# Optimization experiments

Measured on AMD Instinct MI355X. Metric: run time of the kernel, lower is better.

## Reference

```python
"""Hybrid Griffin-style decoder trunk: DEPTH layers, each = (adaLN-modulated pre-RMSNorm ->
parallel RG-LRU branch + stick-breaking attention branch, merged by per-channel sigmoid gates,
one output projection) followed by (adaLN-modulated pre-RMSNorm -> gated MLP with causal
depthwise conv between up-projection and activation).

Inputs:  x (BATCH, SEQ, D_MODEL) float32, c (BATCH, D_MODEL) float32, per-layer parameters
         stacked along a leading DEPTH axis.
Output:  (BATCH, SEQ, D_MODEL)
"""
import math
import jax, jax.numpy as jnp
from jax import lax
import numpy as np

D_MODEL = 1024
BATCH = 4
SEQ = 8192
DEPTH = 2

D_RNN = D_MODEL
RNN_HEADS = 8
RNN_BLOCK = D_RNN // RNN_HEADS
RNN_CONV = 4
RG_C = 8.0
ATT_HEADS = 8
HEAD_DIM = 128
ATT_WIDTH = ATT_HEADS * HEAD_DIM
Q_BLOCK = 128
D_FF = 3 * D_MODEL
FFN_CONV = 3
EPS = 1e-6
IN_SPLITS = (D_RNN, D_RNN, ATT_WIDTH, ATT_WIDTH, ATT_WIDTH, D_MODEL, D_MODEL)
D_IN = sum(IN_SPLITS)


def rmsnorm(x, g):
    x32 = x.astype(jnp.float32)
    y = x32 * lax.rsqrt(jnp.mean(x32 * x32, axis=-1, keepdims=True) + EPS)
    return (y * g.astype(jnp.float32)).astype(x.dtype)


def causal_dwconv(x, w, b):
    k_w = w.shape[0]
    s = x.shape[1]
    xp = jnp.pad(x, ((0, 0), (k_w - 1, 0), (0, 0)))
    out = b + w[0] * xp[:, 0:s]
    for k in range(1, k_w):
        out = out + w[k] * xp[:, k:k + s]
    return out


def rg_lru(x, wa, ba, wx, bx, lam):
    b_, s_, c_ = x.shape
    xh = x.reshape(b_, s_, RNN_HEADS, RNN_BLOCK)
    r = jax.nn.sigmoid(jnp.einsum('bshi,hij->bshj', xh, wa).reshape(b_, s_, c_) + ba)
    i = jax.nn.sigmoid(jnp.einsum('bshi,hij->bshj', xh, wx).reshape(b_, s_, c_) + bx)
    log_a = -RG_C * r.astype(jnp.float32) * jax.nn.softplus(-lam.astype(jnp.float32))
    a = jnp.exp(log_a)
    mult = jnp.sqrt(-jnp.expm1(2.0 * log_a))
    u = mult * (i * x).astype(jnp.float32)

    def step(h, inp):
        a_t, u_t = inp
        h = a_t * h + u_t
        return h, h

    h0 = jnp.zeros((b_, c_), jnp.float32)
    _, hs = lax.scan(step, h0, (jnp.swapaxes(a, 0, 1), jnp.swapaxes(u, 0, 1)))
    return jnp.swapaxes(hs, 0, 1).astype(x.dtype)


def head_rmsnorm(x, g):
    return rmsnorm(x, g)


def stick_breaking_attention(q, k, v):
    b_, s_, h_, d_ = q.shape
    nb = s_ // Q_BLOCK
    scale = 1.0 / math.sqrt(d_)
    kh = jnp.transpose(k, (0, 2, 1, 3))
    vh = jnp.transpose(v, (0, 2, 1, 3))
    qb = jnp.transpose(q.reshape(b_, nb, Q_BLOCK, h_, d_), (1, 0, 3, 2, 4))
    key_pos = jnp.arange(s_)

    def one_block(args):
        q_blk, blk = args
        q_pos = blk * Q_BLOCK + jnp.arange(Q_BLOCK)
        mask = key_pos[None, :] < q_pos[:, None]
        z = jnp.einsum('bhqd,bhkd->bhqk', q_blk, kh).astype(jnp.float32) * scale
        log_beta = jax.nn.log_sigmoid(z)
        log_1mb = jnp.where(mask, log_beta - z, 0.0)
        suffix = lax.cumsum(log_1mb, axis=3, reverse=True) - log_1mb
        attn = jnp.where(mask, jnp.exp(log_beta + suffix), 0.0)
        return jnp.einsum('bhqk,bhkd->bhqd', attn.astype(v.dtype), vh)

    out = lax.map(one_block, (qb, jnp.arange(nb)))
    return jnp.transpose(out, (1, 0, 3, 2, 4)).reshape(b_, s_, h_ * d_)


def setup_inputs(seed: int = 0) -> dict:
    key = jax.random.key(seed)
    ks = jax.random.split(key, 24)
    n = jax.random.normal
    L, D = DEPTH, D_MODEL
    u = jax.random.uniform(ks[10], (L, D_RNN), minval=0.9, maxval=0.999)
    a0 = u ** (1.0 / RG_C)
    lam = jnp.log(a0) - jnp.log1p(-a0)
    return {
        "x": n(ks[0], (BATCH, SEQ, D), jnp.float32),
        "c": n(ks[1], (BATCH, D), jnp.float32),
        "ada_w": n(ks[2], (L, D, 6 * D), jnp.float32) * (0.5 * D ** -0.5),
        "ada_b": n(ks[3], (L, 6 * D), jnp.float32) * 0.01,
        "norm1_g": 1.0 + 0.05 * n(ks[4], (L, D), jnp.float32),
        "w_in": n(ks[5], (L, D, D_IN), jnp.float32) * D ** -0.5,
        "conv_w": n(ks[6], (L, RNN_CONV, D_RNN), jnp.float32) * RNN_CONV ** -0.5,
        "conv_b": n(ks[7], (L, D_RNN), jnp.float32) * 0.01,
        "rg_wa": n(ks[8], (L, RNN_HEADS, RNN_BLOCK, RNN_BLOCK), jnp.float32) * RNN_BLOCK ** -0.5,
        "rg_ba": n(ks[9], (L, D_RNN), jnp.float32) * 0.01,
        "rg_wx": n(ks[11], (L, RNN_HEADS, RNN_BLOCK, RNN_BLOCK), jnp.float32) * RNN_BLOCK ** -0.5,
        "rg_bx": n(ks[12], (L, D_RNN), jnp.float32) * 0.01,
        "rg_lambda": lam.astype(jnp.float32),
        "q_norm_g": 1.0 + 0.05 * n(ks[13], (L, HEAD_DIM), jnp.float32),
        "k_norm_g": 1.0 + 0.05 * n(ks[14], (L, HEAD_DIM), jnp.float32),
        "w_out": n(ks[15], (L, D, D), jnp.float32) * D ** -0.5,
        "norm2_g": 1.0 + 0.05 * n(ks[16], (L, D), jnp.float32),
        "ffn_up": n(ks[17], (L, D, 2 * D_FF), jnp.float32) * D ** -0.5,
        "ffn_conv_w": n(ks[18], (L, FFN_CONV, 2 * D_FF), jnp.float32) * FFN_CONV ** -0.5,
        "ffn_conv_b": n(ks[19], (L, 2 * D_FF), jnp.float32) * 0.01,
        "ffn_down": n(ks[20], (L, D_FF, D), jnp.float32) * D_FF ** -0.5,
    }


def reference(x, c, ada_w, ada_b, norm1_g, w_in, conv_w, conv_b, rg_wa, rg_ba, rg_wx, rg_bx,
              rg_lambda, q_norm_g, k_norm_g, w_out, norm2_g, ffn_up, ffn_conv_w, ffn_conv_b,
              ffn_down):
    b_, s_, d_ = x.shape
    cuts = np.cumsum(IN_SPLITS)[:-1].tolist()
    for l in range(DEPTH):
        mod = c @ ada_w[l] + ada_b[l]
        sh1, sc1, gt1, sh2, sc2, gt2 = [m[:, None, :] for m in jnp.split(mod, 6, axis=-1)]

        h = rmsnorm(x, norm1_g[l]) * (1.0 + sc1) + sh1
        p = h @ w_in[l]
        xr, yr, q, k, v, ga, gb = jnp.split(p, cuts, axis=-1)

        xr = causal_dwconv(xr, conv_w[l], conv_b[l])
        y_a = rg_lru(xr, rg_wa[l], rg_ba[l], rg_wx[l], rg_bx[l], rg_lambda[l]) * jax.nn.gelu(yr)

        q = head_rmsnorm(q.reshape(b_, s_, ATT_HEADS, HEAD_DIM), q_norm_g[l])
        k = head_rmsnorm(k.reshape(b_, s_, ATT_HEADS, HEAD_DIM), k_norm_g[l])
        v = v.reshape(b_, s_, ATT_HEADS, HEAD_DIM)
        y_b = stick_breaking_attention(q, k, v)

        mix = jax.nn.sigmoid(ga) * y_a + jax.nn.sigmoid(gb) * y_b
        x = x + gt1 * (mix @ w_out[l])

        h2 = rmsnorm(x, norm2_g[l]) * (1.0 + sc2) + sh2
        up = causal_dwconv(h2 @ ffn_up[l], ffn_conv_w[l], ffn_conv_b[l])
        g_ff, v_ff = jnp.split(up, 2, axis=-1)
        x = x + gt2 * ((jax.nn.gelu(g_ff) * v_ff) @ ffn_down[l])
    return x
```

## Files before the change

kernel.hip:

```cpp
#include <hip/hip_runtime.h>
#include <hip/hip_cooperative_groups.h>
#include <cstdio>
#include <cstdint>
namespace cg = cooperative_groups;
__device__ __forceinline__ int opaque_tid(int wv) { int t; asm volatile("v_mbcnt_lo_u32_b32 %0, -1, 0\n\tv_mbcnt_hi_u32_b32 %0, -1, %0" : "=v"(t)); return t | (wv << 6); }
__device__ __forceinline__ int opaque_bid() { int t = blockIdx.x; asm volatile("" : "+s"(t)); return t; }
namespace pg8 {
#define PG8_LAS __attribute__((address_space(3)))
typedef unsigned short bf16_t;
typedef short bf16x8 __attribute__((ext_vector_type(8)));
typedef float f32x4 __attribute__((ext_vector_type(4)));
typedef unsigned u32x4 __attribute__((ext_vector_type(4)));
constexpr int BM = 256, BK = 64, HALF = 128, HTB = HALF * BK * 2  , STAGE_BYTES = 8 * HTB, NXCD = 8, WGM = 8;

__host__ __device__ __forceinline__ int lds_byte(int r, int c) { const int st = (r >> 4) * 2 + (c >> 5), rr = r & 15, cc = c & 31, ob = rr * 64 + cc * 2; return st * 1024 + (ob ^ (((ob >> 9) & 1) << 5)); }
__host__ __device__ __forceinline__ void stage_rc(int b, int& R, int& C) { const int st = b / 1024, sb = b % 1024, swz = sb ^ (((sb >> 9) & 1) << 5); R = (st >> 1) * 16 + swz / 64; C = (st & 1) * 32 + (swz % 64) / 2; }
__host__ __device__ __forceinline__ int perm32(int rho) { const int n = rho >> 4, i = rho & 15; return 8 * (i >> 2) + 4 * n + (i & 3); }

struct Unit { int pm, pn; };
struct Gemm { const bf16_t* A; const bf16_t* Bt; int M, N, K; };

struct StaticOrder {
    int nM, nN, nwg, G, c;
    __host__ __device__ void init(int M, int N, int G_, int c_) { nM = M / BM; nN = N / BM; nwg = nM * nN; G = G_; c = c_; }
// ... 224 lines not shown
#define XB_XGEN(j)  (2304 + 64 * (j))
#define XB_TOP      3328
#define XB_TOPGEN   3392
#define XCD_BAR_WORDS 3456
#define XB_SPIN_CAP (1u << 22)
__device__ __forceinline__ unsigned xb_ld(unsigned* p)              { return __hip_atomic_load(p, __ATOMIC_RELAXED, __HIP_MEMORY_SCOPE_AGENT); }
__device__ __forceinline__ unsigned xb_add(unsigned* p, unsigned v) { return __hip_atomic_fetch_add(p, v, __ATOMIC_RELAXED, __HIP_MEMORY_SCOPE_AGENT); }
__device__ __forceinline__ unsigned xb_xcc_id() { return (unsigned)__builtin_amdgcn_s_getreg((3 << 11) | 20) & 0xFu; }
#define XB_SPIN(cond, bar) do { unsigned _sp = 0; while (cond) { __builtin_amdgcn_s_sleep(1); \
    if ((++_sp & 255u) == 0u) { if (xb_ld(&(bar)[XB_TMO])) break; if (_sp > XB_SPIN_CAP) { atomicAdd(&(bar)[XB_TMO], 1u); break; } } } } while (0)
struct XcdBarrier { unsigned* bar; unsigned x; volatile LAS unsigned* st; };
__device__ __forceinline__ XcdBarrier xcd_barrier_post(unsigned* bar, volatile LAS unsigned* st) {
    XcdBarrier b; b.bar = bar; b.x = xb_xcc_id(); b.st = st;
    if (threadIdx.x == 0) (void)xb_add(&bar[XB_XCNT(b.x)], 1u);
    return b;
}
__device__ __forceinline__ void xcd_barrier_complete(unsigned* bar, unsigned x, unsigned& nloc, unsigned& nx) {
    const unsigned G = gridDim.x * gridDim.y * gridDim.z;
    unsigned sum, cnt, mine, sp = 0u;
    for (;;) {
        sum = 0u; cnt = 0u; mine = 0u;
#pragma unroll
        for (unsigned j = 0; j < 16; ++j) { const unsigned c = xb_ld(&bar[XB_XCNT(j)]); sum += c; cnt += (c > 0u) ? 1u : 0u; mine = (j == x) ? c : mine; }
        if (sum == G) break;
        __builtin_amdgcn_s_sleep(1);
        if ((++sp & 255u) == 0u) { if (xb_ld(&bar[XB_TMO])) break; if (sp > XB_SPIN_CAP) { atomicAdd(&bar[XB_TMO], 1u); break; } }
    }
    nloc = mine > 0u ? mine : 1u; nx = cnt > 0u ? cnt : 1u;
}
__device__ __forceinline__ void xcd_barrier(const XcdBarrier& b, const int wv) {
    asm volatile("s_waitcnt vmcnt(0)" ::: "memory");
    __syncthreads();
    if (opaque_tid(wv) == 0) {
        unsigned* bar = b.bar;
        __builtin_amdgcn_s_waitcnt(0);
        unsigned nloc = b.st[0], nx = b.st[1];
        if (nloc == 0u) { xcd_barrier_complete(bar, b.x, nloc, nx); b.st[0] = nloc; b.st[1] = nx; }
        const unsigned old = xb_add(&bar[XB_XSUB(b.x)], 1u);
        const unsigned gen = old / nloc;
        if (old + 1u == (gen + 1u) * nloc) {
            __builtin_amdgcn_fence(__ATOMIC_RELEASE, "agent");
            asm volatile("s_waitcnt vmcnt(0)" ::: "memory");
            const unsigned og = xb_add(&bar[XB_TOP], 1u);
            const unsigned tg = og / nx;
            if (og + 1u == (tg + 1u) * nx) xb_add(&bar[XB_TOPGEN], 1u);
            else XB_SPIN(xb_ld(&bar[XB_TOPGEN]) == tg, bar);
            __builtin_amdgcn_fence(__ATOMIC_ACQUIRE, "agent");
            xb_add(&bar[XB_XGEN(b.x)], 1u);
            asm volatile("s_waitcnt vmcnt(0)" ::: "memory");
        } else {
            XB_SPIN(xb_ld(&bar[XB_XGEN(b.x)]) == gen, bar);
            __builtin_amdgcn_fence(__ATOMIC_ACQUIRE, "agent");
            asm volatile("s_waitcnt vmcnt(0)" ::: "memory");
        }
    }
    __syncthreads();
}

__device__ __forceinline__ float dpp_shr1(float x) { return __builtin_bit_cast(float, __builtin_amdgcn_update_dpp(0, __builtin_bit_cast(int, x), 0x111, 0xf, 0xf, false)); }
struct EpiConvAct {
    static constexpr bool PERM = true, AFTER_DRAIN = false;
    bf16_t* act; bf16_t* halo; const float* cw; const float* cb;
    __device__ __forceinline__ void operator()(const f32x4 (&acc)[2][2][4][2], const pg8::Unit& u, int wr, int wc, int fr, int fq) const {
        const int tb = u.pm * 256 + 128 * wr, c0 = u.pn * 128 + wc * 32 + 8 * fq;
        bf16_t* hp = halo + (size_t)(tb >> 7) * 4 * DFF2;
#pragma unroll
        for (int n = 0; n < 2; ++n) {
            const int c = c0 + 4 * n;
            const f32x4 bg = *(const f32x4*)(cb + c), bv = *(const f32x4*)(cb + DFF + c);
            const f32x4 wg0 = *(const f32x4*)(cw + c), wg1 = *(const f32x4*)(cw + DFF2 + c), wg2 = *(const f32x4*)(cw + 2 * DFF2 + c);
            const f32x4 wv0 = *(const f32x4*)(cw + DFF + c), wv1 = *(const f32x4*)(cw + DFF2 + DFF + c), wv2 = *(const f32x4*)(cw + 2 * DFF2 + DFF + c);
            f32x4 pg6, pg7, pv6, pv7;
#pragma unroll
            for (int j = 0; j < 4; ++j) { pg6[j] = dpp_shr1(acc[1][0][2][n][j]); pg7[j] = dpp_shr1(acc[1][0][3][n][j]); pv6[j] = dpp_shr1(acc[1][1][2][n][j]); pv7[j] = dpp_shr1(acc[1][1][3][n][j]); }
#pragma unroll
            for (int q = 0; q < 8; ++q) {
                const f32x4 g = acc[q >> 2][0][q & 3][n], v = acc[q >> 2][1][q & 3][n];
                const f32x4 g1 = q >= 1 ? acc[(q - 1 + 8) % 8 >> 2][0][(q - 1 + 8) % 8 & 3][n] : pg7, g2 = q >= 2 ? acc[(q - 2 + 8) % 8 >> 2][0][(q - 2 + 8) % 8 & 3][n] : (q == 1 ? pg7 : pg6);
                const f32x4 v1 = q >= 1 ? acc[(q - 1 + 8) % 8 >> 2][1][(q - 1 + 8) % 8 & 3][n] : pv7, v2 = q >= 2 ? acc[(q - 2 + 8) % 8 >> 2][1][(q - 2 + 8) % 8 & 3][n] : (q == 1 ? pv7 : pv6);
                const f32x4 g1e = q == 0 ? pg7 : g1, g2e = q == 0 ? pg6 : g2, v1e = q == 0 ? pv7 : v1, v2e = q == 0 ? pv6 : v2;
                float o[4];
#pragma unroll
                for (int j = 0; j < 4; ++j) { const float cg = bg[j] + wg0[j] * g2e[j] + wg1[j] * g1e[j] + wg2[j] * g[j]; const float cv = bv[j] + wv0[j] * v2e[j] + wv1[j] * v1e[j] + wv2[j] * v[j]; o[j] = gelu_tanh(cg) * cv; }
                if (fr > 0 || q >= 2) { u32x2 w; w.x = pk2(o[0], o[1]); w.y = pk2(o[2], o[3]); *(u32x2*)(act + (size_t)(tb + 8 * fr + q) * DFF + c) = w; }
                if ((fr == 0 && q < 2) || (fr == 15 && q >= 6)) { const int r = q < 2 ? q : q - 4; u32x2 wgp, wvp; wgp.x = pk2(g[0], g[1]); wgp.y = pk2(g[2], g[3]); wvp.x = pk2(v[0], v[1]); wvp.y = pk2(v[2], v[3]);
                    *(u32x2*)(hp + (size_t)r * DFF2 + c) = wgp; *(u32x2*)(hp + (size_t)r * DFF2 + DFF + c) = wvp; }
            }
        }
    }
};

struct Args { const float* in[21]; float* out; unsigned char* ws; };
typedef const __attribute__((address_space(4))) Args* ArgsP;

__device__ void p0_mod(ArgsP a, LAS unsigned char* lds, const int wv) {
    const int tid = opaque_tid(wv), w = tid >> 6, lane = tid & 63;
    const float* c = a->in[1]; const float* aw = a->in[2]; const float* ab = a->in[3]; float* mod = (float*)(a->ws + WS_MOD);
    LAS float* red = (LAS float*)lds;
    for (int grp = blockIdx.x; grp < NL * 6144 / 48; grp += gridDim.x) {
        const int gl = grp * 48 + (lane < 48 ? lane : 47), l = gl / 6144, j = gl % 6144;
        const float* wp = aw + (size_t)l * DM * 6144 + j;
        float s0 = 0.f, s1 = 0.f, s2 = 0.f, s3 = 0.f;
#pragma unroll 16
        for (int k = w * 128; k < w * 128 + 128; ++k) { const float wv = wp[(size_t)k * 6144]; s0 += c[k] * wv; s1 += c[DM + k] * wv; s2 += c[2 * DM + k] * wv; s3 += c[3 * DM + k] * wv; }
        red[(w * 4 + 0) * 64 + lane] = s0; red[(w * 4 + 1) * 64 + lane] = s1; red[(w * 4 + 2) * 64 + lane] = s2; red[(w * 4 + 3) * 64 + lane] = s3;
        __syncthreads();
        if (tid < 256 && lane < 48) { const int b = tid >> 6; float s = ab[(size_t)l * 6144 + j];
#pragma unroll
            for (int ww = 0; ww < 8; ++ww) s += red[(ww * 4 + b) * 64 + lane];
            mod[((size_t)l * NB + b) * 6144 + j] = s; }
        __syncthreads();
    }
    bf16_t* gw = (bf16_t*)(a->ws + WS_GW);
    for (size_t idx = (size_t)blockIdx.x * NTH + tid; idx < (size_t)NL * 2 * 8 * 128 * 128; idx += (size_t)gridDim.x * NTH) {
        const int i = idx & 127, j = (idx >> 7) & 127, h = (idx >> 14) & 7, mat = (idx >> 17) & 1, l = (int)(idx >> 18);
        const float* src = a->in[mat ? 10 : 8];
        const float v = src[(((size_t)l * 8 + h) * 128 + i) * 128 + j];
        gw[idx] = (bf16_t)(pk2(v, v) & 0xffff);
    }
}
struct TMat { const float* W; bf16_t* Wt; int K, N, rmode, ntn; };
__device__ __forceinline__ TMat tmat_of(ArgsP a, int mi) {
    const int l = mi >> 2, k = mi & 3; bf16_t* wl = (bf16_t*)(a->ws + WS_W) + (size_t)l * W_LAYER_E; TMat m;
    if (k == 0) { m.W = a->in[5] + (size_t)l * DM * DIN; m.Wt = wl; m.K = DM; m.N = DIN; m.rmode = 1; }
    else if (k == 1) { m.W = a->in[15] + (size_t)l * DM * DM; m.Wt = wl + W_IN_E; m.K = DM; m.N = DM; m.rmode = 0; }
    else if (k == 2) { m.W = a->in[17] + (size_t)l * DM * DFF2; m.Wt = wl + W_IN_E + W_OUT_E; m.K = DM; m.N = DFF2; m.rmode = 2; }
    else { m.W = a->in[20] + (size_t)l * DFF * DM; m.Wt = wl + W_IN_E + W_OUT_E + W_UP_E; m.K = DFF; m.N = DM; m.rmode = 0; }
    m.ntn = m.N / 64; return m;
}
constexpr int TILES_IN = (DM / 64) * (DIN / 64), TILES_OUT = (DM / 64) * (DM / 64), TILES_UP = (DM / 64) * (DFF2 / 64), TILES_DN = (DFF / 64) * (DM / 64), TILES_L = TILES_IN + TILES_OUT + TILES_UP + TILES_DN;
__device__ __forceinline__ void tile_of(int g, int& mi, int& tile) {
    const int l = g / TILES_L; int r = g - l * TILES_L; int k = 0;
    if (r >= TILES_IN) { r -= TILES_IN; k = 1; if (r >= TILES_OUT) { r -= TILES_OUT; k = 2; if (r >= TILES_UP) { r -= TILES_UP; k = 3; } } }
    mi = l * 4 + k; tile = r;
}
__device__ void p0_weights(ArgsP a, LAS unsigned char* lds, const int wv) {
    LAS float* t = (LAS float*)lds;
    const int tid = opaque_tid(wv); const int G = gridDim.x;
    int g = blockIdx.x; if (g >= NL * TILES_L) return;
    int mi, tile; tile_of(g, mi, tile); TMat m = tmat_of(a, mi);
    f32x4 v0, v1;
    { const int k0 = (tile / m.ntn) * 64, n0 = (tile % m.ntn) * 64; const float* p = m.W + (size_t)(k0 + (tid >> 4)) * m.N + n0 + (tid & 15) * 4; v0 = *(const f32x4*)p; v1 = *(const f32x4*)(p + (size_t)32 * m.N); }
    for (;;) {
        const int k0 = (tile / m.ntn) * 64, n0 = (tile % m.ntn) * 64; const TMat cm = m;
        { const int k = tid >> 4, n = (tid & 15) * 4;
          t[k * 65 + n] = v0[0]; t[k * 65 + n + 1] = v0[1]; t[k * 65 + n + 2] = v0[2]; t[k * 65 + n + 3] = v0[3];
          t[(k + 32) * 65 + n] = v1[0]; t[(k + 32) * 65 + n + 1] = v1[1]; t[(k + 32) * 65 + n + 2] = v1[2]; t[(k + 32) * 65 + n + 3] = v1[3]; }
        g += G; const bool more = g < NL * TILES_L;
        if (more) { tile_of(g, mi, tile); m = tmat_of(a, mi); const int k1 = (tile / m.ntn) * 64, n1 = (tile % m.ntn) * 64;
            const float* p = m.W + (size_t)(k1 + (tid >> 4)) * m.N + n1 + (tid & 15) * 4; v0 = *(const f32x4*)p; v1 = *(const f32x4*)(p + (size_t)32 * m.N); }
        __syncthreads();
        { const int n = tid >> 3, p = tid & 7; float v[8];
#pragma unroll
          for (int e = 0; e < 8; ++e) v[e] = t[(p * 8 + e) * 65 + n];
          u32x4 w; w.x = pk2(v[0], v[1]); w.y = pk2(v[2], v[3]); w.z = pk2(v[4], v[5]); w.w = pk2(v[6], v[7]);
          int nr = n0 + n; if (cm.rmode == 1) nr = nr < 2048 ? nr : (nr < 5120 ? nr + 2048 : nr - 3072);
          else if (cm.rmode == 2) nr = nr < DFF ? ((nr >> 7) * 256 + (nr & 127)) : (((nr - DFF) >> 7) * 256 + 128 + ((nr - DFF) & 127));
          *(u32x4*)(cm.Wt + (size_t)nr * cm.K + k0 + p * 8) = w; }
        __syncthreads();
        if (!more) break;
    }
}
__device__ void norm_phase(const float* __restrict__ x, const float* __restrict__ g, const float* __restrict__ modl  , int shk, int sck, bf16_t* __restrict__ xn, const int wv) {
    const int tid = opaque_tid(wv); const int w = tid >> 6, lane = tid & 63;
    for (int row = blockIdx.x * 8 + w; row < MTOK; row += gridDim.x * 8) {
        const int b = row / SEQ; const float* xr = x + (size_t)row * DM; f32x4 v[4]; float ss = 0.f;
#pragma unroll
        for (int i = 0; i < 4; ++i) { v[i] = *(const f32x4*)(xr + lane * 4 + 256 * i); ss += v[i][0] * v[i][0] + v[i][1] * v[i][1] + v[i][2] * v[i][2] + v[i][3] * v[i][3]; }
#pragma unroll
        for (int o = 32; o >= 1; o >>= 1) ss += __shfl_xor(ss, o);
        const float rstd = rsqrtf(ss * (1.0f / DM) + EPS);
        const float* sh = modl + (size_t)b * 6144 + shk * 1024; const float* sc = modl + (size_t)b * 6144 + sck * 1024;
#pragma unroll
        for (int i = 0; i < 4; ++i) { const int c = lane * 4 + 256 * i; const f32x4 gg = *(const f32x4*)(g + c), s1 = *(const f32x4*)(sc + c), s0 = *(const f32x4*)(sh + c);
            f32x4 y;
#pragma unroll
            for (int j = 0; j < 4; ++j) y[j] = v[i][j] * rstd * gg[j] * (1.0f + s1[j]) + s0[j];
            u32x2 o; o.x = pk2(y[0], y[1]); o.y = pk2(y[2], y[3]); *(u32x2*)(xn + (size_t)row * DM + c) = o; }
    }
}
constexpr int KP = 272, VP = 136;
constexpr float DEAD = 1e-30f;
__device__ void attn_phase(ArgsP a, int l, LAS unsigned char* lds, const int wv) {
    const int tid = opaque_tid(wv), w = __builtin_amdgcn_readfirstlane(tid >> 6), lane = tid & 63, fr = lane & 15, fq = lane >> 4;
    LAS unsigned char* Ks = lds; LAS unsigned char* Vt = lds + 64 * KP; LAS int* flags = (LAS int*)(lds + 64 * KP + 128 * VP);
    const bf16_t* Qb = (const bf16_t*)(a->ws + WS_P); bf16_t* Yb = (bf16_t*)(a->ws + WS_P + 3 * PBUF); const bf16_t* Kb = (const bf16_t*)(a->ws + WS_P + PBUF); const bf16_t* Vb = (const bf16_t*)(a->ws + WS_P + 2 * PBUF);
    const float* gq = a->in[13] + l * 128; const float* gk = a->in[14] + l * 128;
    const int sp = tid & 15, skp = tid >> 4;
    float gks[8];
#pragma unroll
    for (int e = 0; e < 8; ++e) gks[e] = gk[sp * 8 + e];
    const int nunits = NB * 8 * (SEQ / 256);
    for (int unit = blockIdx.x; unit < nunits; unit += gridDim.x) {
        const int qt = (SEQ / 256 - 1) - unit / (NB * 8), bh = unit % (NB * 8), b = bh >> 3, hh = bh & 7;
        const size_t rowbase = (size_t)b * SEQ; const int t0 = qt * 256, r0 = t0 + 32 * w;
        int kb = qt * 4 + 3;
        u32x4 kr[2], vr[2];
#pragma unroll
        for (int i = 0; i < 2; ++i) { const size_t grow = rowbase + kb * 64 + 2 * skp + i; kr[i] = *(const u32x4*)(Kb + grow * DM + hh * 128 + sp * 8); vr[i] = *(const u32x4*)(Vb + grow * DM + hh * 128 + sp * 8); }
        bf16x8 qf[2][4];
#pragma unroll
        for (int rb = 0; rb < 2; ++rb) {
            const bf16_t* qp = Qb + (rowbase + r0 + 16 * rb + fr) * DM + hh * 128 + 8 * fq; u32x4 raw[4]; float ss = 0.f;
#pragma unroll
            for (int ks = 0; ks < 4; ++ks) { raw[ks] = *(const u32x4*)(qp + 32 * ks);
#pragma unroll
                for (int j = 0; j < 4; ++j) { const float x0 = bflo(raw[ks][j]), x1 = bfhi(raw[ks][j]); ss += x0 * x0 + x1 * x1; } }
            ss += __shfl_xor(ss, 16); ss += __shfl_xor(ss, 32);
            const float rs = rsqrtf(ss * (1.0f / 128.0f) + EPS) * (0.08838834764831845f * 1.4426950408889634f);
#pragma unroll
            for (int ks = 0; ks < 4; ++ks) { u32x4 o;
#pragma unroll
                for (int j = 0; j < 4; ++j) { const int d = 32 * ks + 8 * fq + 2 * j; o[j] = pk2(bflo(raw[ks][j]) * rs * gq[d], bfhi(raw[ks][j]) * rs * gq[d + 1]); }
                qf[rb][ks] = __builtin_bit_cast(bf16x8, o); }
        }
        f32x4 O[2][8];
#pragma unroll
        for (int rb = 0; rb < 2; ++rb)
#pragma unroll
            for (int db = 0; db < 8; ++db) O[rb][db] = (f32x4){0.f, 0.f, 0.f, 0.f};
        float carry[2] = {1.f, 1.f};
        bool alive = true;
        for (;;) {
#pragma unroll
            for (int i = 0; i < 2; ++i) { float x[8]; float ss = 0.f;
#pragma unroll
                for (int j = 0; j < 4; ++j) { x[2 * j] = bflo(kr[i][j]); x[2 * j + 1] = bfhi(kr[i][j]); ss += x[2 * j] * x[2 * j] + x[2 * j + 1] * x[2 * j + 1]; }
                ss += __shfl_xor(ss, 1); ss += __shfl_xor(ss, 2); ss += __shfl_xor(ss, 4); ss += __shfl_xor(ss, 8);
                const float rs = rsqrtf(ss * (1.0f / 128.0f) + EPS);
                u32x4 o;
#pragma unroll
                for (int j = 0; j < 4; ++j) o[j] = pk2(x[2 * j] * rs * gks[2 * j], x[2 * j + 1] * rs * gks[2 * j + 1]);
                *(LAS u32x4*)(Ks + (2 * skp + i) * KP + sp * 16) = o; }
            { const int wsz = skp ^ (sp & 14);
#pragma unroll
              for (int j = 0; j < 4; ++j) { *(LAS unsigned*)(Vt + (sp * 8 + 2 * j) * VP + wsz * 4) = (vr[0][j] & 0xffffu) | (vr[1][j] << 16); *(LAS unsigned*)(Vt + (sp * 8 + 2 * j + 1) * VP + wsz * 4) = (vr[0][j] >> 16) | (vr[1][j] & 0xffff0000u); } }
            __syncthreads();
            if (kb > 0) {
#pragma unroll
                for (int i = 0; i < 2; ++i) { const size_t grow = rowbase + (kb - 1) * 64 + 2 * skp + i; kr[i] = *(const u32x4*)(Kb + grow * DM + hh * 128 + sp * 8); vr[i] = *(const u32x4*)(Vb + grow * DM + hh * 128 + sp * 8); } }
            const bool active = alive && (kb * 64 < r0 + 31);
            if (active) {
                f32x4 S[2][4];
#pragma unroll
                for (int nb = 0; nb < 4; ++nb) {
                    bf16x8 kf[4];
#pragma unroll
                    for (int ks = 0; ks < 4; ++ks) kf[ks] = *(const LAS bf16x8*)(Ks + (16 * nb + fr) * KP + (32 * ks + 8 * fq) * 2);
#pragma unroll
                    for (int rb = 0; rb < 2; ++rb) { f32x4 sacc = (f32x4){0.f, 0.f, 0.f, 0.f};
#pragma unroll
                        for (int ks = 0; ks < 4; ++ks) sacc = __builtin_amdgcn_mfma_f32_16x16x32_bf16(kf[ks], qf[rb][ks], sacc, 0, 0, 0);
                        S[rb][nb] = sacc; }
                }
                const bool diag = (kb * 64 + 63 >= r0);
                unsigned pw[2][4][2];
#pragma unroll
                for (int rb = 0; rb < 2; ++rb) {
                    const int q = r0 + 16 * rb + fr; float bt[4][4], suf[4][4], T[4], ab[4];
#pragma unroll
                    for (int nb = 0; nb < 4; ++nb) { float run = 1.f;
#pragma unroll
                        for (int e = 3; e >= 0; --e) { const float z2 = __builtin_amdgcn_fmed3f(S[rb][nb][e], -115.f, 115.f);
                            const float E = __builtin_amdgcn_exp2f(-z2); float be = __builtin_amdgcn_rcpf(1.0f + E); float om = E * be;
                            if (diag) { const bool mk = (kb * 64 + 16 * nb + 4 * fq + e) < q; be = mk ? be : 0.f; om = mk ? om : 1.f; }
                            bt[nb][e] = be; suf[nb][e] = run; run *= om; }
                        const float g1 = __shfl_xor(run, 16), g2 = __shfl_xor(run, 32), g3 = __shfl_xor(g1, 32);
                        T[nb] = (run * g1) * (g2 * g3); ab[nb] = fq == 0 ? (g1 * g2 * g3) : fq == 1 ? (g2 * g3) : fq == 2 ? g1 : 1.f; }
                    float hi = carry[rb];
#pragma unroll
                    for (int nb = 3; nb >= 0; --nb) { const float base = hi * ab[nb];
                        pw[rb][nb][0] = pk2(bt[nb][0] * base * suf[nb][0], bt[nb][1] * base * suf[nb][1]); pw[rb][nb][1] = pk2(bt[nb][2] * base * suf[nb][2], bt[nb][3] * base * suf[nb][3]); hi *= T[nb]; }
                    carry[rb] = hi;
                }
#pragma unroll
                for (int ks2 = 0; ks2 < 2; ++ks2) {
                    bf16x8 pf[2];
#pragma unroll
                    for (int rb = 0; rb < 2; ++rb) { u32x4 t; t.x = pw[rb][2 * ks2][0]; t.y = pw[rb][2 * ks2][1]; t.z = pw[rb][2 * ks2 + 1][0]; t.w = pw[rb][2 * ks2 + 1][1]; pf[rb] = __builtin_bit_cast(bf16x8, t); }
#pragma unroll
                    for (int db = 0; db < 8; ++db) { const LAS unsigned char* vrow = Vt + (16 * db + fr) * VP;
                        const u32x2 va = *(const LAS u32x2*)(vrow + 4 * ((16 * ks2 + 2 * fq) ^ (2 * db))), vb = *(const LAS u32x2*)(vrow + 4 * ((16 * ks2 + 8 + 2 * fq) ^ (2 * db)));
                        u32x4 t; t.x = va.x; t.y = va.y; t.z = vb.x; t.w = vb.y; const bf16x8 vf = __builtin_bit_cast(bf16x8, t);
#pragma unroll
                        for (int rb = 0; rb < 2; ++rb) O[rb][db] = __builtin_amdgcn_mfma_f32_16x16x32_bf16(vf, pf[rb], O[rb][db], 0, 0, 0); }
                }
                alive = !__all((carry[0] < DEAD) && (carry[1] < DEAD));
            }
            if (lane == 0) flags[w] = alive ? 1 : 0;
            __syncthreads();
            int any = 0;
#pragma unroll
            for (int ww = 0; ww < 8; ++ww) any |= flags[ww];
            --kb;
            if (!any || kb < 0) break;
        }
#pragma unroll
        for (int rb = 0; rb < 2; ++rb) { bf16_t* op = Yb + (rowbase + r0 + 16 * rb + fr) * DM + hh * 128 + 4 * fq;
#pragma unroll
            for (int db = 0; db < 8; ++db) { u32x2 o; o.x = pk2(O[rb][db][0], O[rb][db][1]); o.y = pk2(O[rb][db][2], O[rb][db][3]); *(u32x2*)(op + 16 * db) = o; } }
    }
}
constexpr int XP = 272;
template <bool FINAL>
__device__ void rnn_phase(ArgsP a, int l, LAS unsigned char* lds, const int wv) {
    const int tid = opaque_tid(wv), w = __builtin_amdgcn_readfirstlane(tid >> 6), lane = tid & 63, fr = lane & 15, fq = lane >> 4;
    LAS unsigned char* XC = lds; LAS unsigned char* HT = lds + RT * XP;
    const bf16_t* XR = (const bf16_t*)(a->ws + WS_P); const bf16_t* GY = (const bf16_t*)(a->ws + WS_P + PBUF); const bf16_t* SGA = (const bf16_t*)(a->ws + WS_P + 2 * PBUF);
    const bf16_t* SGB = (const bf16_t*)(a->ws + WS_P + 4 * PBUF); const bf16_t* YB = (const bf16_t*)(a->ws + WS_P + 3 * PBUF); bf16_t* MIX = (bf16_t*)(a->ws + WS_XN);
    float* SUM = (float*)(a->ws + WS_SUM); const float* HIN = (const float*)(a->ws + WS_HIN);
    const bf16_t* gw = (const bf16_t*)(a->ws + WS_GW) + (size_t)l * 2 * 8 * 16384;
    const float* cw = a->in[6] + (size_t)l * 4 * DM; const float* cb = a->in[7] + (size_t)l * DM;
    const float* ba = a->in[9] + (size_t)l * DM; const float* bx = a->in[11] + (size_t)l * DM; const float* lam = a->in[12] + (size_t)l * DM;
    const int sp = tid & 15, stok = tid >> 4;
    const int nunits = NB * 8 * NT;
    for (int unit = blockIdx.x; unit < nunits; unit += gridDim.x) {
        const int hh = unit & 7, b = (unit >> 3) & 3, j = unit >> 5; const int t0 = j * RT; const size_t rowbase = (size_t)b * SEQ;
        const int cbase = hh * 128;
        { float wv[4][8], bv[8];
#pragma unroll
          for (int e = 0; e < 8; ++e) { bv[e] = cb[cbase + sp * 8 + e];
#pragma unroll
              for (int k = 0; k < 4; ++k) wv[k][e] = cw[k * DM + cbase + sp * 8 + e]; }
#pragma unroll
          for (int i = 0; i < 4; ++i) { const int t = t0 + stok + 32 * i; float acc[8];
#pragma unroll
              for (int e = 0; e < 8; ++e) acc[e] = bv[e];
#pragma unroll
              for (int k = 0; k < 4; ++k) { const int ts = t - 3 + k; if (ts >= 0) { const u32x4 r = *(const u32x4*)(XR + (rowbase + ts) * DM + cbase + sp * 8);
#pragma unroll
                  for (int jj = 0; jj < 4; ++jj) { acc[2 * jj] += wv[k][2 * jj] * bflo(r[jj]); acc[2 * jj + 1] += wv[k][2 * jj + 1] * bfhi(r[jj]); } } }
              u32x4 o; o.x = pk2(acc[0], acc[1]); o.y = pk2(acc[2], acc[3]); o.z = pk2(acc[4], acc[5]); o.w = pk2(acc[6], acc[7]);
              *(LAS u32x4*)(XC + (stok + 32 * i) * XP + sp * 16) = o; } }
        bf16x8 wa[4], wx[4];
        { const bf16_t* pa = gw + ((size_t)(0 * 8 + hh) * 128 + 16 * w + fr) * 128 + 8 * fq; const bf16_t* px = gw + ((size_t)(1 * 8 + hh) * 128 + 16 * w + fr) * 128 + 8 * fq;
#pragma unroll
          for (int ks = 0; ks < 4; ++ks) { wa[ks] = *(const bf16x8*)(pa + 32 * ks); wx[ks] = *(const bf16x8*)(px + 32 * ks); } }
        const int c = cbase + 16 * w + fr;
        const float bac = ba[c], bxc = bx[c]; const float lm = lam[c]; const float sp8 = 8.0f * (fmaxf(-lm, 0.f) + __logf(1.0f + __expf(-fabsf(lm))));
        __syncthreads();
        f32x4 A[8], U[8];
#pragma unroll
        for (int mb = 0; mb < 8; ++mb) { f32x4 ra = (f32x4){0.f, 0.f, 0.f, 0.f}, rx = ra;
#pragma unroll
            for (int ks = 0; ks < 4; ++ks) { const bf16x8 xf = *(const LAS bf16x8*)(XC + (16 * mb + fr) * XP + (32 * ks + 8 * fq) * 2);
                ra = __builtin_amdgcn_mfma_f32_16x16x32_bf16(xf, wa[ks], ra, 0, 0, 0); rx = __builtin_amdgcn_mfma_f32_16x16x32_bf16(xf, wx[ks], rx, 0, 0, 0); }
#pragma unroll
            for (int e = 0; e < 4; ++e) { const float r = sigmoidf_(ra[e] + bac), ig = sigmoidf_(rx[e] + bxc); const float la = -sp8 * r; const float av = __expf(la);
                const float x2 = 2.0f * la; const float om = x2 > -0.02f ? -x2 * (1.0f + x2 * (0.5f + x2 * (1.0f / 6.0f))) : 1.0f - av * av;
                const float xc = bf2f(*(const LAS bf16_t*)(XC + (16 * mb + 4 * fq + e) * XP + (16 * w + fr) * 2));
                ra[e] = av; rx[e] = sqrtf(om) * ig * xc; }
            A[mb] = ra; U[mb] = rx; }
        float H = 0.f, Pp = 1.0f;
        if (FINAL) H = HIN[((size_t)b * NT + j) * DM + c];
#pragma unroll
        for (int mb = 0; mb < 8; ++mb) {
            float Ag = A[mb][0] * A[mb][1] * A[mb][2] * A[mb][3];
            float Ug = ((U[mb][0] * A[mb][1] + U[mb][1]) * A[mb][2] + U[mb][2]) * A[mb][3] + U[mb][3];
            { const float a1 = __shfl_up(Ag, 16), u1 = __shfl_up(Ug, 16); if (fq >= 1) { Ug = Ag * u1 + Ug; Ag = Ag * a1; } }
            { const float a2 = __shfl_up(Ag, 32), u2 = __shfl_up(Ug, 32); if (fq >= 2) { Ug = Ag * u2 + Ug; Ag = Ag * a2; } }
            if (FINAL) {
                const float ap = __shfl_up(Ag, 16), up = __shfl_up(Ug, 16);
                float h = fq == 0 ? H : ap * H + up;
#pragma unroll
                for (int e = 0; e < 4; ++e) { h = A[mb][e] * h + U[mb][e]; *(LAS bf16_t*)(HT + (16 * mb + 4 * fq + e) * XP + (16 * w + fr) * 2) = (bf16_t)(pk2(h, h) & 0xffff); }
            }
            const float Am = __shfl(Ag, 48 + fr), Um = __shfl(Ug, 48 + fr);
            H = Am * H + Um; Pp *= Am;
        }
        if (!FINAL) { if (fq == 0) { float* s = SUM + (((size_t)b * NT + j) * DM + c) * 2; s[0] = Pp; s[1] = H; } }
        else {
            __syncthreads();
#pragma unroll
            for (int i = 0; i < 4; ++i) { const int tl = stok + 32 * i; const size_t go = (rowbase + t0 + tl) * DM + cbase + sp * 8;
                const u32x4 hv = *(const LAS u32x4*)(HT + tl * XP + sp * 16); const u32x4 g = *(const u32x4*)(GY + go), s1 = *(const u32x4*)(SGA + go), s2 = *(const u32x4*)(SGB + go), yb = *(const u32x4*)(YB + go);
                u32x4 o;
#pragma unroll
                for (int jj = 0; jj < 4; ++jj) o[jj] = pk2(bflo(s1[jj]) * bflo(hv[jj]) * bflo(g[jj]) + bflo(s2[jj]) * bflo(yb[jj]), bfhi(s1[jj]) * bfhi(hv[jj]) * bfhi(g[jj]) + bfhi(s2[jj]) * bfhi(yb[jj]));
                *(u32x4*)(MIX + go) = o; }
        }
        __syncthreads();
    }
}
__device__ void carry_phase(ArgsP a, const int wv) {
    const float* SUM = (const float*)(a->ws + WS_SUM); float* HIN = (float*)(a->ws + WS_HIN);
    const int gt = blockIdx.x * NTH + opaque_tid(wv); if (gt >= NB * DM) return;
    const int b = gt / DM, c = gt % DM; float H = 0.f;
#pragma unroll 8
    for (int j = 0; j < NT; ++j) { const size_t o = ((size_t)b * NT + j) * DM + c; HIN[o] = H; const float p = SUM[o * 2], h = SUM[o * 2 + 1]; H = p * H + h; }
}
__device__ void ffn_fixup(ArgsP a, int l, const int wv) {
    bf16_t* ACT = (bf16_t*)(a->ws + WS_P); const bf16_t* HALO = (const bf16_t*)(a->ws + WS_P + ACT_BYTES);
    const float* cw = a->in[18] + (size_t)l * 3 * DFF2; const float* cb = a->in[19] + (size_t)l * DFF2;
    const int nitems = (MTOK / 128) * (DFF / 8);
    for (int it = blockIdx.x * NTH + opaque_tid(wv); it < nitems; it += gridDim.x * NTH) {
        const int cgp = it % (DFF / 8), wb = it / (DFF / 8); const int c0 = cgp * 8, t0 = wb * 128; const bool first = (t0 & (SEQ - 1)) == 0;
        const bf16_t* hc = HALO + (size_t)wb * 4 * DFF2; const bf16_t* hpv = hc - 4 * DFF2;
        u32x4 z = (u32x4){0, 0, 0, 0}; u32x4 gm2 = z, gm1 = z, vm2 = z, vm1 = z;
        if (!first) { gm2 = *(const u32x4*)(hpv + 2 * DFF2 + c0); gm1 = *(const u32x4*)(hpv + 3 * DFF2 + c0); vm2 = *(const u32x4*)(hpv + 2 * DFF2 + DFF + c0); vm1 = *(const u32x4*)(hpv + 3 * DFF2 + DFF + c0); }
        const u32x4 g0 = *(const u32x4*)(hc + c0), g1 = *(const u32x4*)(hc + DFF2 + c0), v0 = *(const u32x4*)(hc + DFF + c0), v1 = *(const u32x4*)(hc + DFF2 + DFF + c0);
        u32x4 o0, o1;
#pragma unroll
        for (int jj = 0; jj < 4; ++jj) {
            float r0[2], r1[2];
#pragma unroll
            for (int hl = 0; hl < 2; ++hl) { const int c = c0 + 2 * jj + hl;
                const float wg0 = cw[c], wg1 = cw[DFF2 + c], wg2 = cw[2 * DFF2 + c], wv0 = cw[DFF + c], wv1 = cw[DFF2 + DFF + c], wv2 = cw[2 * DFF2 + DFF + c], bg = cb[c], bv = cb[DFF + c];
                const float G2 = hl ? bfhi(gm2[jj]) : bflo(gm2[jj]), G1 = hl ? bfhi(gm1[jj]) : bflo(gm1[jj]), Ga = hl ? bfhi(g0[jj]) : bflo(g0[jj]), Gb = hl ? bfhi(g1[jj]) : bflo(g1[jj]);
                const float V2 = hl ? bfhi(vm2[jj]) : bflo(vm2[jj]), V1 = hl ? bfhi(vm1[jj]) : bflo(vm1[jj]), Va = hl ? bfhi(v0[jj]) : bflo(v0[jj]), Vb = hl ? bfhi(v1[jj]) : bflo(v1[jj]);
                r0[hl] = gelu_tanh(bg + wg0 * G2 + wg1 * G1 + wg2 * Ga) * (bv + wv0 * V2 + wv1 * V1 + wv2 * Va);
                r1[hl] = gelu_tanh(bg + wg0 * G1 + wg1 * Ga + wg2 * Gb) * (bv + wv0 * V1 + wv1 * Va + wv2 * Vb); }
            o0[jj] = pk2(r0[0], r0[1]); o1[jj] = pk2(r1[0], r1[1]); }
        *(u32x4*)(ACT + (size_t)t0 * DFF + c0) = o0; *(u32x4*)(ACT + (size_t)(t0 + 1) * DFF + c0) = o1;
    }
}
constexpr int LDS_BYTES = 136 * 1024;
__global__ void __launch_bounds__(NTH, 2) mk_fwd(Args a_unused) {
    ArgsP a = (ArgsP)__builtin_amdgcn_kernarg_segment_ptr(); asm volatile("" : "+s"(a));
    const int wv = __builtin_amdgcn_readfirstlane(threadIdx.x >> 6);
    extern __shared__ __attribute__((aligned(16))) unsigned char lds_raw[];
    LAS unsigned char* lds = (LAS unsigned char*)lds_raw;
    cg::grid_group grid = cg::this_grid();
    volatile LAS unsigned* xbst = (volatile LAS unsigned*)(lds + LDS_BYTES - 16);
    if (threadIdx.x < 4) xbst[threadIdx.x] = 0u;
    __syncthreads();
    const XcdBarrier xbar = xcd_barrier_post((unsigned*)(a->ws + WS_BAR), xbst);
    const int G = gridDim.x, bid = blockIdx.x;
    float* mod = (float*)(a->ws + WS_MOD);
    bf16_t* XN = (bf16_t*)(a->ws + WS_XN); bf16_t* P = (bf16_t*)(a->ws + WS_P);
#ifndef REPMASK
#define REPMASK 0
#endif
#ifndef XSYNC
#define XSYNC 0
#endif
#define RUN(k, ...) for (int _r = 0; _r < (((REPMASK >> (k)) & 1) ? 2 : 1); ++_r) { __VA_ARGS__ xcd_barrier(xbar, wv); }
    for (int _r = 0; _r < ((REPMASK & 1) ? 2 : 1); ++_r) { p0_mod(a, lds, wv); p0_weights(a, lds, wv); grid.sync(); }
    for (int _x = 0; _x < XSYNC; ++_x) xcd_barrier(xbar, wv);
    for (int l = 0; l < NL; ++l) {
        const float* modl = mod + (size_t)l * NB * 6144;
        const bf16_t* wl = (const bf16_t*)(a->ws + WS_W) + (size_t)l * W_LAYER_E;
        const float* xin = l == 0 ? a->in[0] : a->out;
        RUN(1, norm_phase(xin, a->in[4] + l * DM, modl, 0, 1, XN, wv);)
        RUN(2, { pg8::Gemm g{XN, wl + (size_t)4096 * DM, MTOK, 3072, DM}; pg8::StaticOrder S; S.init(MTOK, 3072, G, bid);
          EpiSplit E{P, (size_t)MTOK * DM, 0x0000, 0}; pg8::gemm_phase<EpiSplit, pg8::StaticOrder, true, true>(lds, g, S, E, wv); })
        RUN(3, attn_phase(a, l, lds, wv);)
        RUN(4, { pg8::Gemm g{XN, wl, MTOK, 4096, DM}; pg8::StaticOrder S; S.init(MTOK, 4096, G, bid);
          EpiSplit E{P, (size_t)MTOK * DM, 0x2210, 1}; pg8::gemm_phase<EpiSplit, pg8::StaticOrder, true, true>(lds, g, S, E, wv); })
        RUN(5, rnn_phase<false>(a, l, lds, wv);)
        RUN(6, carry_phase(a, wv);)
        RUN(7, rnn_phase<true>(a, l, lds, wv);)
        RUN(13, { pg8::Gemm g{XN, wl + W_IN_E, MTOK, DM, DM}; pg8::StaticOrder S; S.init(MTOK, DM, G, bid);
          EpiRes E{xin, a->out, modl + 2 * 1024, 0}; pg8::gemm_phase<EpiRes, pg8::StaticOrder, true, true>(lds, g, S, E, wv); })
        RUN(9, norm_phase(a->out, a->in[16] + l * DM, modl, 3, 4, XN, wv);)
        RUN(10, { pg8::Gemm g{XN, wl + W_IN_E + W_OUT_E, MTOK, DFF2, DM}; pg8::StaticOrder S; S.init(MTOK, DFF2, G, bid);
          EpiConvAct E{P, (bf16_t*)(a->ws + WS_P + ACT_BYTES), a->in[18] + (size_t)l * 3 * DFF2, a->in[19] + (size_t)l * DFF2};
          pg8::gemm_phase<EpiConvAct, pg8::StaticOrder, true, true, true>(lds, g, S, E, wv); })
        RUN(11, ffn_fixup(a, l, wv);)
        RUN(13, { pg8::Gemm g{P, wl + W_IN_E + W_OUT_E + W_UP_E, MTOK, DM, DFF}; pg8::StaticOrder S; S.init(MTOK, DM, G, bid);
          EpiRes E{a->out, a->out, modl + 5 * 1024, 0}; pg8::gemm_phase<EpiRes, pg8::StaticOrder, true, true>(lds, g, S, E, wv); })
    }
}
extern "C" void kernel_launch(void* const* d_in, const int* in_sizes, int n_in, void* d_out, int out_size, void* d_ws, size_t ws_size, hipStream_t stream) {
    static int grid = 0;
    if (!grid) {
        int dev = 0, cus = 0, per_cu = 0;
        (void)hipGetDevice(&dev);
        (void)hipDeviceGetAttribute(&cus, hipDeviceAttributeMultiprocessorCount, dev);
        (void)hipFuncSetAttribute((const void*)mk_fwd, hipFuncAttributeMaxDynamicSharedMemorySize, LDS_BYTES);
        (void)hipOccupancyMaxActiveBlocksPerMultiprocessor(&per_cu, (const void*)mk_fwd, NTH, LDS_BYTES);
        if (per_cu < 1) per_cu = 1;
        grid = cus * per_cu;
        if (ws_size < WS_END) { fprintf(stderr, "kernel_launch: workspace too small: %zu < %zu\n", ws_size, (size_t)WS_END); grid = -1; }
        if (n_in != 21 || out_size != MTOK * DM) { fprintf(stderr, "kernel_launch: unexpected shapes\n"); grid = -1; }
    }
    if (grid < 0) return;
    (void)hipMemsetAsync((char*)d_ws + WS_BAR, 0, XCD_BAR_WORDS * 4, stream);
    Args a{};
    for (int i = 0; i < 21; ++i) a.in[i] = (const float*)d_in[i];
    a.out = (float*)d_out; a.ws = (unsigned char*)d_ws;
    void* args[] = {&a};
    hipError_t e = hipLaunchCooperativeKernel((const void*)mk_fwd, dim3(grid), dim3(NTH), args, LDS_BYTES, stream);
    if (e != hipSuccess) fprintf(stderr, "cooperative launch failed: %s (grid %d)\n", hipGetErrorString(e), grid);
}
```

Before: 3.627 ms.

## Replace second RG-LRU recompute pass with linear carry fixup mix phase

Measured after the change: 3.361 ms. 1.08x faster.

```diff
diff --git a/kernel.hip b/kernel.hip
--- a/kernel.hip
+++ b/kernel.hip
@@ -550,42 +550,45 @@
     }
 }
 constexpr int XP = 272;
-template <bool FINAL>
 __device__ void rnn_phase(ArgsP a, int l, LAS unsigned char* lds, const int wv) {
     const int tid = opaque_tid(wv), w = __builtin_amdgcn_readfirstlane(tid >> 6), lane = tid & 63, fr = lane & 15, fq = lane >> 4;
-    LAS unsigned char* XC = lds; LAS unsigned char* HT = lds + RT * XP;
-    const bf16_t* XR = (const bf16_t*)(a->ws + WS_P); const bf16_t* GY = (const bf16_t*)(a->ws + WS_P + PBUF); const bf16_t* SGA = (const bf16_t*)(a->ws + WS_P + 2 * PBUF);
-    const bf16_t* SGB = (const bf16_t*)(a->ws + WS_P + 4 * PBUF); const bf16_t* YB = (const bf16_t*)(a->ws + WS_P + 3 * PBUF); bf16_t* MIX = (bf16_t*)(a->ws + WS_XN);
-    float* SUM = (float*)(a->ws + WS_SUM); const float* HIN = (const float*)(a->ws + WS_HIN);
+    LAS unsigned char* XC = lds; LAS unsigned char* HT = lds + RT * XP; LAS unsigned char* PT = lds + 2 * RT * XP;
+    const bf16_t* XR = (const bf16_t*)(a->ws + WS_P); const bf16_t* GY = (const bf16_t*)(a->ws + WS_P + PBUF); bf16_t* SGA = (bf16_t*)(a->ws + WS_P + 2 * PBUF);
+    bf16_t* SGB = (bf16_t*)(a->ws + WS_P + 4 * PBUF); const bf16_t* YB = (const bf16_t*)(a->ws + WS_P + 3 * PBUF);
+    float* SUM = (float*)(a->ws + WS_SUM);
     const bf16_t* gw = (const bf16_t*)(a->ws + WS_GW) + (size_t)l * 2 * 8 * 16384;
     const float* cw = a->in[6] + (size_t)l * 4 * DM; const float* cb = a->in[7] + (size_t)l * DM;
     const float* ba = a->in[9] + (size_t)l * DM; const float* bx = a->in[11] + (size_t)l * DM; const float* lam = a->in[12] + (size_t)l * DM;
-    const int sp = tid & 15, stok = tid >> 4;
+    const int sp = tid & 15, tg = tid >> 4;
     const int nunits = NB * 8 * NT;
     for (int unit = blockIdx.x; unit < nunits; unit += gridDim.x) {
         const int hh = unit & 7, b = (unit >> 3) & 3, j = unit >> 5; const int t0 = j * RT; const size_t rowbase = (size_t)b * SEQ;
         const int cbase = hh * 128;
-        { float wv[4][8], bv[8];
+        { u32x4 r[7];
+#pragma unroll
+          for (int i = 0; i < 7; ++i) { const int ts = t0 + 4 * tg - 3 + i; r[i] = (u32x4){0, 0, 0, 0}; if (ts >= 0) r[i] = *(const u32x4*)(XR + (rowbase + ts) * DM + cbase + sp * 8); }
+          float wvv[4][8], bv[8];
 #pragma unroll
           for (int e = 0; e < 8; ++e) { bv[e] = cb[cbase + sp * 8 + e];
 #pragma unroll
-              for (int k = 0; k < 4; ++k) wv[k][e] = cw[k * DM + cbase + sp * 8 + e]; }
-#pragma unroll
-          for (int i = 0; i < 4; ++i) { const int t = t0 + stok + 32 * i; float acc[8];
+              for (int k = 0; k < 4; ++k) wvv[k][e] = cw[k * DM + cbase + sp * 8 + e]; }
+#pragma unroll
+          for (int i = 0; i < 4; ++i) { float acc[8];
 #pragma unroll
               for (int e = 0; e < 8; ++e) acc[e] = bv[e];
 #pragma unroll
-              for (int k = 0; k < 4; ++k) { const int ts = t - 3 + k; if (ts >= 0) { const u32x4 r = *(const u32x4*)(XR + (rowbase + ts) * DM + cbase + sp * 8);
-#pragma unroll
-                  for (int jj = 0; jj < 4; ++jj) { acc[2 * jj] += wv[k][2 * jj] * bflo(r[jj]); acc[2 * jj + 1] += wv[k][2 * jj + 1] * bfhi(r[jj]); } } }
+              for (int k = 0; k < 4; ++k) {
+#pragma unroll
+                  for (int jj = 0; jj < 4; ++jj) { acc[2 * jj] += wvv[k][2 * jj] * bflo(r[i + k][jj]); acc[2 * jj + 1] += wvv[k][2 * jj + 1] * bfhi(r[i + k][jj]); } }
               u32x4 o; o.x = pk2(acc[0], acc[1]); o.y = pk2(acc[2], acc[3]); o.z = pk2(acc[4], acc[5]); o.w = pk2(acc[6], acc[7]);
-              *(LAS u32x4*)(XC + (stok + 32 * i) * XP + sp * 16) = o; } }
+              *(LAS u32x4*)(XC + (4 * tg + i) * XP + sp * 16) = o; } }
         bf16x8 wa[4], wx[4];
         { const bf16_t* pa = gw + ((size_t)(0 * 8 + hh) * 128 + 16 * w + fr) * 128 + 8 * fq; const bf16_t* px = gw + ((size_t)(1 * 8 + hh) * 128 + 16 * w + fr) * 128 + 8 * fq;
 #pragma unroll
           for (int ks = 0; ks < 4; ++ks) { wa[ks] = *(const bf16x8*)(pa + 32 * ks); wx[ks] = *(const bf16x8*)(px + 32 * ks); } }
         const int c = cbase + 16 * w + fr;
-        const float bac = ba[c], bxc = bx[c]; const float lm = lam[c]; const float sp8 = 8.0f * (fmaxf(-lm, 0.f) + __logf(1.0f + __expf(-fabsf(lm))));
+        const float bac = ba[c], bxc = bx[c]; const float lm = lam[c];
+        const float sp8l = 8.0f * 1.4426950408889634f * (fmaxf(-lm, 0.f) + __logf(1.0f + __expf(-fabsf(lm))));
         __syncthreads();
         f32x4 A[8], U[8];
 #pragma unroll
@@ -594,40 +597,43 @@
             for (int ks = 0; ks < 4; ++ks) { const bf16x8 xf = *(const LAS bf16x8*)(XC + (16 * mb + fr) * XP + (32 * ks + 8 * fq) * 2);
                 ra = __builtin_amdgcn_mfma_f32_16x16x32_bf16(xf, wa[ks], ra, 0, 0, 0); rx = __builtin_amdgcn_mfma_f32_16x16x32_bf16(xf, wx[ks], rx, 0, 0, 0); }
 #pragma unroll
-            for (int e = 0; e < 4; ++e) { const float r = sigmoidf_(ra[e] + bac), ig = sigmoidf_(rx[e] + bxc); const float la = -sp8 * r; const float av = __expf(la);
-                const float x2 = 2.0f * la; const float om = x2 > -0.02f ? -x2 * (1.0f + x2 * (0.5f + x2 * (1.0f / 6.0f))) : 1.0f - av * av;
+            for (int e = 0; e < 4; ++e) { const float r = __builtin_amdgcn_rcpf(1.0f + __builtin_amdgcn_exp2f(-1.4426950408889634f * (ra[e] + bac)));
+                const float ig = __builtin_amdgcn_rcpf(1.0f + __builtin_amdgcn_exp2f(-1.4426950408889634f * (rx[e] + bxc)));
+                const float la2 = -sp8l * r; const float av = __builtin_amdgcn_exp2f(la2);
+                const float x2 = 1.3862943611198906f * la2;
+                const float om = x2 > -0.02f ? -x2 * (1.0f + x2 * (0.5f + x2 * (1.0f / 6.0f))) : 1.0f - av * av;
                 const float xc = bf2f(*(const LAS bf16_t*)(XC + (16 * mb + 4 * fq + e) * XP + (16 * w + fr) * 2));
-                ra[e] = av; rx[e] = sqrtf(om) * ig * xc; }
+                ra[e] = av; rx[e] = __builtin_amdgcn_sqrtf(om) * ig * xc; }
             A[mb] = ra; U[mb] = rx; }
+        u32x4 mg[4], ms1[4], ms2[4], myb[4];
+#pragma unroll
+        for (int i = 0; i < 4; ++i) { const size_t go = (rowbase + t0 + 4 * tg + i) * DM + cbase + sp * 8; mg[i] = *(const u32x4*)(GY + go); ms1[i] = *(const u32x4*)(SGA + go); ms2[i] = *(const u32x4*)(SGB + go); myb[i] = *(const u32x4*)(YB + go); }
         float H = 0.f, Pp = 1.0f;
-        if (FINAL) H = HIN[((size_t)b * NT + j) * DM + c];
 #pragma unroll
         for (int mb = 0; mb < 8; ++mb) {
             float Ag = A[mb][0] * A[mb][1] * A[mb][2] * A[mb][3];
             float Ug = ((U[mb][0] * A[mb][1] + U[mb][1]) * A[mb][2] + U[mb][2]) * A[mb][3] + U[mb][3];
             { const float a1 = __shfl_up(Ag, 16), u1 = __shfl_up(Ug, 16); if (fq >= 1) { Ug = Ag * u1 + Ug; Ag = Ag * a1; } }
             { const float a2 = __shfl_up(Ag, 32), u2 = __shfl_up(Ug, 32); if (fq >= 2) { Ug = Ag * u2 + Ug; Ag = Ag * a2; } }
-            if (FINAL) {
-                const float ap = __shfl_up(Ag, 16), up = __shfl_up(Ug, 16);
-                float h = fq == 0 ? H : ap * H + up;
-#pragma unroll
-                for (int e = 0; e < 4; ++e) { h = A[mb][e] * h + U[mb][e]; *(LAS bf16_t*)(HT + (16 * mb + 4 * fq + e) * XP + (16 * w + fr) * 2) = (bf16_t)(pk2(h, h) & 0xffff); }
-            }
+            const float ap = __shfl_up(Ag, 16), up = __shfl_up(Ug, 16);
+            float h = fq == 0 ? H : ap * H + up, p = fq == 0 ? Pp : ap * Pp;
+#pragma unroll
+            for (int e = 0; e < 4; ++e) { h = A[mb][e] * h + U[mb][e]; p *= A[mb][e]; const unsigned hp2 = pk2(h, p); const int off = (16 * mb + 4 * fq + e) * XP + (16 * w + fr) * 2;
+                *(LAS bf16_t*)(HT + off) = (bf16_t)(hp2 & 0xffff); *(LAS bf16_t*)(PT + off) = (bf16_t)(hp2 >> 16); }
             const float Am = __shfl(Ag, 48 + fr), Um = __shfl(Ug, 48 + fr);
             H = Am * H + Um; Pp *= Am;
         }
-        if (!FINAL) { if (fq == 0) { float* s = SUM + (((size_t)b * NT + j) * DM + c) * 2; s[0] = Pp; s[1] = H; } }
-        else {
-            __syncthreads();
-#pragma unroll
-            for (int i = 0; i < 4; ++i) { const int tl = stok + 32 * i; const size_t go = (rowbase + t0 + tl) * DM + cbase + sp * 8;
-                const u32x4 hv = *(const LAS u32x4*)(HT + tl * XP + sp * 16); const u32x4 g = *(const u32x4*)(GY + go), s1 = *(const u32x4*)(SGA + go), s2 = *(const u32x4*)(SGB + go), yb = *(const u32x4*)(YB + go);
-                u32x4 o;
-#pragma unroll
-                for (int jj = 0; jj < 4; ++jj) o[jj] = pk2(bflo(s1[jj]) * bflo(hv[jj]) * bflo(g[jj]) + bflo(s2[jj]) * bflo(yb[jj]), bfhi(s1[jj]) * bfhi(hv[jj]) * bfhi(g[jj]) + bfhi(s2[jj]) * bfhi(yb[jj]));
-                *(u32x4*)(MIX + go) = o; }
-        }
+        if (fq == 0) { float* sm = SUM + (((size_t)b * NT + j) * DM + c) * 2; sm[0] = Pp; sm[1] = H; }
         __syncthreads();
+#pragma unroll
+        for (int i = 0; i < 4; ++i) { const int tl = 4 * tg + i; const size_t go = (rowbase + t0 + tl) * DM + cbase + sp * 8;
+            const u32x4 hv = *(const LAS u32x4*)(HT + tl * XP + sp * 16), pv = *(const LAS u32x4*)(PT + tl * XP + sp * 16);
+            u32x4 o0, o1;
+#pragma unroll
+            for (int jj = 0; jj < 4; ++jj) { const float ga = bflo(ms1[i][jj]) * bflo(mg[i][jj]), gb = bfhi(ms1[i][jj]) * bfhi(mg[i][jj]);
+                o0[jj] = pk2(ga * bflo(hv[jj]) + bflo(ms2[i][jj]) * bflo(myb[i][jj]), gb * bfhi(hv[jj]) + bfhi(ms2[i][jj]) * bfhi(myb[i][jj]));
+                o1[jj] = pk2(ga * bflo(pv[jj]), gb * bfhi(pv[jj])); }
+            *(u32x4*)(SGB + go) = o0; *(u32x4*)(SGA + go) = o1; }
     }
 }
 __device__ void carry_phase(ArgsP a, const int wv) {
@@ -636,6 +642,18 @@
     const int b = gt / DM, c = gt % DM; float H = 0.f;
 #pragma unroll 8
     for (int j = 0; j < NT; ++j) { const size_t o = ((size_t)b * NT + j) * DM + c; HIN[o] = H; const float p = SUM[o * 2], h = SUM[o * 2 + 1]; H = p * H + h; }
+}
+__device__ void mix_phase(ArgsP a, const int wv) {
+    const bf16_t* M0 = (const bf16_t*)(a->ws + WS_P + 4 * PBUF); const bf16_t* M1 = (const bf16_t*)(a->ws + WS_P + 2 * PBUF); bf16_t* MIX = (bf16_t*)(a->ws + WS_XN); const float* HIN = (const float*)(a->ws + WS_HIN);
+    for (int it = blockIdx.x * NTH + opaque_tid(wv); it < (MTOK / 32) * (DM / 8); it += gridDim.x * NTH) {
+        const int pc = it & 127, rg = it >> 7; const int row0 = rg * 32, b = row0 / SEQ, j = (row0 % SEQ) / RT;
+        const float* hp = HIN + ((size_t)b * NT + j) * DM + pc * 8; const f32x4 h0 = *(const f32x4*)hp, h1 = *(const f32x4*)(hp + 4);
+#pragma unroll 8
+        for (int r = 0; r < 32; ++r) { const size_t go = (size_t)(row0 + r) * DM + pc * 8; const u32x4 m0 = *(const u32x4*)(M0 + go), m1 = *(const u32x4*)(M1 + go); u32x4 o;
+            o.x = pk2(bflo(m0.x) + bflo(m1.x) * h0[0], bfhi(m0.x) + bfhi(m1.x) * h0[1]); o.y = pk2(bflo(m0.y) + bflo(m1.y) * h0[2], bfhi(m0.y) + bfhi(m1.y) * h0[3]);
+            o.z = pk2(bflo(m0.z) + bflo(m1.z) * h1[0], bfhi(m0.z) + bfhi(m1.z) * h1[1]); o.w = pk2(bflo(m0.w) + bflo(m1.w) * h1[2], bfhi(m0.w) + bfhi(m1.w) * h1[3]);
+            *(u32x4*)(MIX + go) = o; }
+    }
 }
 __device__ void ffn_fixup(ArgsP a, int l, const int wv) {
     bf16_t* ACT = (bf16_t*)(a->ws + WS_P); const bf16_t* HALO = (const bf16_t*)(a->ws + WS_P + ACT_BYTES);
@@ -695,9 +713,9 @@
         RUN(3, attn_phase(a, l, lds, wv);)
         RUN(4, { pg8::Gemm g{XN, wl, MTOK, 4096, DM}; pg8::StaticOrder S; S.init(MTOK, 4096, G, bid);
           EpiSplit E{P, (size_t)MTOK * DM, 0x2210, 1}; pg8::gemm_phase<EpiSplit, pg8::StaticOrder, true, true>(lds, g, S, E, wv); })
-        RUN(5, rnn_phase<false>(a, l, lds, wv);)
+        RUN(5, rnn_phase(a, l, lds, wv);)
         RUN(6, carry_phase(a, wv);)
-        RUN(7, rnn_phase<true>(a, l, lds, wv);)
+        RUN(7, mix_phase(a, wv);)
         RUN(13, { pg8::Gemm g{XN, wl + W_IN_E, MTOK, DM, DM}; pg8::StaticOrder S; S.init(MTOK, DM, G, bid);
           EpiRes E{xin, a->out, modl + 2 * 1024, 0}; pg8::gemm_phase<EpiRes, pg8::StaticOrder, true, true>(lds, g, S, E, wv); })
         RUN(9, norm_phase(a->out, a->in[16] + l * DM, modl, 3, 4, XN, wv);)
```
